# Kernel tuning notes

Hardware: AMD Instinct MI355X
Metric: run time of the kernel (lower is better)

Reference implementation:

```python
"""Hybrid chunk-causal streaming-encoder trunk (DEPTH layers + final RMSNorm).

Even layers: RMSNorm -> one combined input projection whose columns are split
between (A) chunked band attention with a learned clipped relative-position
bias (each 64-frame chunk attends to itself and the previous 8 chunks) and
(B) a gated short depthwise causal convolution; the two outputs are
concatenated and sent through one output projection; residual add.
Odd layers: RMSNorm -> (C) gMLP spatial gating unit over 128-position blocks
with a chunk-causal masked 128x128 position-mixing matrix per channel group;
residual add. Every layer then runs RMSNorm -> dense SwiGLU FFN -> residual.

Input  x: (BATCH, SEQ, D_MODEL) float32
Output  : (BATCH, SEQ, D_MODEL)
"""
import jax, jax.numpy as jnp
from jax import lax

D_MODEL = 2048
BATCH = 4
SEQ = 2048
DEPTH = 4

CHUNK = 64
A_HEAD_DIM = 128
A_WIDTH = D_MODEL // 2
A_HEADS = A_WIDTH // A_HEAD_DIM
A_LEFT_CHUNKS = 8
A_BAND = A_LEFT_CHUNKS + 1
A_MAX_REL = 256
B_WIDTH = D_MODEL - A_WIDTH
CONV_WIDTH = 3
C_BLOCK = 128
C_WIDTH = D_MODEL
C_GROUPS = 8
FFN_HIDDEN = -(-8 * D_MODEL // (3 * 256)) * 256
N_EVEN = (DEPTH + 1) // 2
N_ODD = DEPTH // 2
EPS = 1e-6
NEG_INF = -1e30


def rms_norm(x, g):
    x32 = x.astype(jnp.float32)
    y = x32 * lax.rsqrt(jnp.mean(x32 * x32, axis=-1, keepdims=True) + EPS)
    return (y * g.astype(jnp.float32)).astype(x.dtype)


def layer_norm(x, g, b):
    x32 = x.astype(jnp.float32)
    mu = jnp.mean(x32, axis=-1, keepdims=True)
    xc = x32 - mu
    var = jnp.mean(xc * xc, axis=-1, keepdims=True)
    y = xc * lax.rsqrt(var + EPS) * g.astype(jnp.float32) + b.astype(jnp.float32)
    return y.astype(x.dtype)


def band_attention(q, k, v, rel_bias):
    bsz, seq, heads, dh = q.shape
    nc = seq // CHUNK
    qc = q.reshape(bsz, nc, CHUNK, heads, dh)
    pad = ((0, 0), (A_LEFT_CHUNKS * CHUNK, 0), (0, 0), (0, 0))
    kp = jnp.pad(k, pad).reshape(bsz, nc + A_LEFT_CHUNKS, CHUNK, heads, dh)
    vp = jnp.pad(v, pad).reshape(bsz, nc + A_LEFT_CHUNKS, CHUNK, heads, dh)
    band_idx = jnp.arange(nc)[:, None] + jnp.arange(A_BAND)[None, :]
    kb = kp[:, band_idx].reshape(bsz, nc, A_BAND * CHUNK, heads, dh)
    vb = vp[:, band_idx].reshape(bsz, nc, A_BAND * CHUNK, heads, dh)
    scores = jnp.einsum('bnqhd,bnkhd->bhnqk', qc, kb).astype(jnp.float32) * (dh ** -0.5)
    q_pos = jnp.arange(CHUNK)[:, None] + A_LEFT_CHUNKS * CHUNK
    k_pos = jnp.arange(A_BAND * CHUNK)[None, :]
    rel_idx = jnp.clip(q_pos - k_pos, -A_MAX_REL, A_MAX_REL) + A_MAX_REL
    bias = rel_bias.astype(jnp.float32)[:, rel_idx]
    scores = scores + bias[:, None]
    valid = jnp.repeat(band_idx >= A_LEFT_CHUNKS, CHUNK, axis=1)
    scores = jnp.where(valid[None, None, :, None, :], scores, NEG_INF)
    p = jax.nn.softmax(scores, axis=-1).astype(v.dtype)
    out = jnp.einsum('bhnqk,bnkhd->bnqhd', p, vb)
    return out.reshape(bsz, seq, heads * dh)


def gated_short_conv(b_gate, c_gate, h, conv_w):
    z = c_gate * h
    seq = z.shape[1]
    zp = jnp.pad(z, ((0, 0), (CONV_WIDTH - 1, 0), (0, 0)))
    y = conv_w[0] * zp[:, 0:seq]
    for j in range(1, CONV_WIDTH):
        y = y + conv_w[j] * zp[:, j:j + seq]
    return b_gate * y


def mixer_ab(h, w_in, rel_bias, conv_w, w_out):
    bsz, seq, _ = h.shape
    proj = h @ w_in
    cuts = [A_WIDTH, 2 * A_WIDTH, 3 * A_WIDTH, 3 * A_WIDTH + B_WIDTH, 3 * A_WIDTH + 2 * B_WIDTH]
    q, k, v, b_gate, c_gate, hv = jnp.split(proj, cuts, axis=-1)
    shp = (bsz, seq, A_HEADS, A_HEAD_DIM)
    attn = band_attention(q.reshape(shp), k.reshape(shp), v.reshape(shp), rel_bias)
    conv = gated_short_conv(b_gate, c_gate, hv, conv_w)
    return jnp.concatenate([attn, conv], axis=-1) @ w_out


def mixer_c(h, w_in, ln_g, ln_b, w_s, b_s, w_out):
    bsz, seq, _ = h.shape
    nb = seq // C_BLOCK
    z = jax.nn.gelu(h @ w_in, approximate=False)
    u, v = jnp.split(z, 2, axis=-1)
    v = layer_norm(v, ln_g, ln_b)
    pos = jnp.arange(C_BLOCK)
    mask = (pos[None, :] // CHUNK) <= (pos[:, None] // CHUNK)
    w_m = jnp.where(mask[None], w_s, jnp.zeros_like(w_s))
    vg = v.reshape(bsz, nb, C_BLOCK, C_GROUPS, C_WIDTH // C_GROUPS)
    s = jnp.einsum('gts,bnsgd->bntgd', w_m, vg) + jnp.transpose(b_s)[:, :, None]
    return (u * s.reshape(bsz, seq, C_WIDTH)) @ w_out


def swiglu(h, w_gate, w_up, w_down):
    return (jax.nn.silu(h @ w_gate) * (h @ w_up)) @ w_down


def setup_inputs(seed: int = 0) -> dict:
    key = jax.random.key(seed)
    ks = jax.random.split(key, 17)
    nrm = jax.random.normal
    f32 = jnp.float32
    in_ab = 3 * A_WIDTH + 3 * B_WIDTH
    return {
        'x': nrm(ks[0], (BATCH, SEQ, D_MODEL), f32),
        'mix_norm': 1.0 + 0.02 * nrm(ks[1], (DEPTH, D_MODEL), f32),
        'ab_w_in': nrm(ks[2], (N_EVEN, D_MODEL, in_ab), f32) * D_MODEL ** -0.5,
        'ab_rel_bias': 0.5 * nrm(ks[3], (N_EVEN, A_HEADS, 2 * A_MAX_REL + 1), f32),
        'ab_conv_w': nrm(ks[4], (N_EVEN, CONV_WIDTH, B_WIDTH), f32) * CONV_WIDTH ** -0.5,
        'ab_w_out': nrm(ks[5], (N_EVEN, A_WIDTH + B_WIDTH, D_MODEL), f32) * (A_WIDTH + B_WIDTH) ** -0.5,
        'c_w_in': nrm(ks[6], (N_ODD, D_MODEL, 2 * C_WIDTH), f32) * D_MODEL ** -0.5,
        'c_ln_g': 1.0 + 0.02 * nrm(ks[7], (N_ODD, C_WIDTH), f32),
        'c_ln_b': 0.02 * nrm(ks[8], (N_ODD, C_WIDTH), f32),
        'c_w_s': nrm(ks[9], (N_ODD, C_GROUPS, C_BLOCK, C_BLOCK), f32) * C_BLOCK ** -0.5,
        'c_b_s': 1.0 + 0.02 * nrm(ks[10], (N_ODD, C_GROUPS, C_BLOCK), f32),
        'c_w_out': nrm(ks[11], (N_ODD, C_WIDTH, D_MODEL), f32) * C_WIDTH ** -0.5,
        'ffn_norm': 1.0 + 0.02 * nrm(ks[12], (DEPTH, D_MODEL), f32),
        'ffn_w_gate': nrm(ks[13], (DEPTH, D_MODEL, FFN_HIDDEN), f32) * D_MODEL ** -0.5,
        'ffn_w_up': nrm(ks[14], (DEPTH, D_MODEL, FFN_HIDDEN), f32) * D_MODEL ** -0.5,
        'ffn_w_down': nrm(ks[15], (DEPTH, FFN_HIDDEN, D_MODEL), f32) * FFN_HIDDEN ** -0.5,
        'final_norm': 1.0 + 0.02 * nrm(ks[16], (D_MODEL,), f32),
    }


def reference(x, mix_norm, ab_w_in, ab_rel_bias, ab_conv_w, ab_w_out, c_w_in, c_ln_g, c_ln_b,
              c_w_s, c_b_s, c_w_out, ffn_norm, ffn_w_gate, ffn_w_up, ffn_w_down, final_norm):
    for layer in range(DEPTH):
        i = layer // 2
        h = rms_norm(x, mix_norm[layer])
        if layer % 2 == 0:
            x = x + mixer_ab(h, ab_w_in[i], ab_rel_bias[i], ab_conv_w[i], ab_w_out[i])
        else:
            x = x + mixer_c(h, c_w_in[i], c_ln_g[i], c_ln_b[i], c_w_s[i], c_b_s[i], c_w_out[i])
        h = rms_norm(x, ffn_norm[layer])
        x = x + swiglu(h, ffn_w_gate[layer], ffn_w_up[layer], ffn_w_down[layer])
    return rms_norm(x, final_norm)
```

## Files before the change

kernel.hip:

```cpp
#include <hip/hip_runtime.h>
#include <hip/hip_cooperative_groups.h>
#include <cstdio>
#include <cstdint>
namespace cg = cooperative_groups;
namespace pg8 {
#define PG8_LAS __attribute__((address_space(3)))
typedef unsigned short bf16_t;
typedef short bf16x8 __attribute__((ext_vector_type(8)));
typedef float f32x4 __attribute__((ext_vector_type(4)));
typedef unsigned u32x4 __attribute__((ext_vector_type(4)));
constexpr int BM = 256, BK = 64, HALF = 128, HTB = HALF * BK * 2  , STAGE_BYTES = 8 * HTB, NXCD = 8, WGM = 8;

__host__ __device__ __forceinline__ int lds_byte(int r, int c) { const int st = (r >> 4) * 2 + (c >> 5), rr = r & 15, cc = c & 31, ob = rr * 64 + cc * 2; return st * 1024 + (ob ^ (((ob >> 9) & 1) << 5)); }
__host__ __device__ __forceinline__ void stage_rc(int b, int& R, int& C) { const int st = b / 1024, sb = b % 1024, swz = sb ^ (((sb >> 9) & 1) << 5); R = (st >> 1) * 16 + swz / 64; C = (st & 1) * 32 + (swz % 64) / 2; }
__host__ __device__ __forceinline__ int perm32(int rho) { const int n = rho >> 4, i = rho & 15; return 8 * (i >> 2) + 4 * n + (i & 3); }

struct Unit { int pm, pn; };
struct Gemm { const bf16_t* A; const bf16_t* Bt; int M, N, K; };

struct StaticOrder {
    int nM, nN, nwg, G, c;
    __host__ __device__ void init(int M, int N, int G_, int c_) { nM = M / BM; nN = N / BM; nwg = nM * nN; G = G_; c = c_; }
    __host__ __device__ bool next(int i, Unit& u) const {
        const long L = (long)i * G + c; if (L >= nwg) return false;
        int wgid = (int)L; { const int q = nwg / NXCD, r = nwg % NXCD, xcd = wgid % NXCD, off = wgid / NXCD; wgid = (xcd < r ? xcd * (q + 1) : r * (q + 1) + (xcd - r) * q) + off; }
        const int nig = WGM * nN, gid = wgid / nig, fm = gid * WGM, gsz = (nM - fm) < WGM ? (nM - fm) : WGM;
        u.pm = fm + ((wgid % nig) % gsz); u.pn = (wgid % nig) / gsz; return true;
    }
    __device__ __forceinline__ void a_ready(const Unit&) const {}
    __device__ __forceinline__ void done(const Unit&) const {}
};

typedef float cvt_f32x2 __attribute__((ext_vector_type(2))); typedef __bf16 cvt_bf16x2 __attribute__((ext_vector_type(2)));
__device__ __forceinline__ unsigned cvt_pk_bf16(float lo, float hi) { const cvt_f32x2 v = {lo, hi}; return __builtin_bit_cast(unsigned, __builtin_convertvector(v, cvt_bf16x2)); }
typedef float f32x2 __attribute__((ext_vector_type(2)));
__device__ __forceinline__ f32x2 gelu_pk(f32x2 v) {
    const f32x2 av = __builtin_elementwise_abs(v), d = av * 0.2316418882f + 1.0f;
    f32x2 t; t.x = __builtin_amdgcn_rcpf(d.x); t.y = __builtin_amdgcn_rcpf(d.y);
    f32x2 q = t * 0.5307027145f + (-0.7265760135f); q = q * t + 0.7107068705f; q = q * t + (-0.142248368f); q = q * t + 0.127414796f; q = q * t;
    const f32x2 s = (v * v) * (-0.72134752044f);
    f32x2 e; e.x = __builtin_amdgcn_exp2f(s.x); e.y = __builtin_amdgcn_exp2f(s.y);
    const f32x2 m = v * (q * e), r = v - m;
    f32x2 o; o.x = v.x < 0.f ? m.x : r.x; o.y = v.y < 0.f ? m.y : r.y; return o;
}
constexpr float RMS_EPS = 1e-6f;
__device__ __forceinline__ float row_rs(const float* stats, int row) {
    const f32x4 a = *(const f32x4*)(stats + (size_t)row * 8), b = *(const f32x4*)(stats + (size_t)row * 8 + 4);
    const float s = ((a[0] + a[1]) + (a[2] + a[3])) + ((b[0] + b[1]) + (b[2] + b[3]));
    return __builtin_amdgcn_rsqf(s * (1.0f / 2048.0f) + RMS_EPS);
}
#define RS_LOOKUP() ((u.pm == pm0) ? rstab[ai * HALF + wr * 64 + m * 16 + fr] : row_rs(stats, row))
struct EpiScaleBf16 {
    static constexpr bool PERM = true, AFTER_DRAIN = false;
    bf16_t* O; int ldc; const float* stats; const PG8_LAS float* rstab; int pm0;
    __device__ __forceinline__ void prefill(int tid) const { if (pm0 >= 0 && tid < 256) ((PG8_LAS float*)rstab)[tid] = row_rs(stats, pm0 * BM + tid); }
    __device__ __forceinline__ void operator()(const f32x4 (&acc)[2][2][4][2], const Unit& u, int wr, int wc, int fr, int fq) const {
        const int row0 = u.pm * BM + wr * 64 + fr, col0 = u.pn * BM + wc * 32 + 8 * fq;
#pragma unroll
        for (int ai = 0; ai < 2; ++ai)
#pragma unroll
            for (int m = 0; m < 4; ++m) { const int row = row0 + ai * HALF + m * 16; const float rs = RS_LOOKUP(); bf16_t* rowp = O + (size_t)row * ldc + col0;
#pragma unroll
                for (int bj = 0; bj < 2; ++bj) { const f32x4 v0 = acc[ai][bj][m][0] * rs, v1 = acc[ai][bj][m][1] * rs;
                    u32x4 w; w.x = cvt_pk_bf16(v0[0], v0[1]); w.y = cvt_pk_bf16(v0[2], v0[3]); w.z = cvt_pk_bf16(v1[0], v1[1]); w.w = cvt_pk_bf16(v1[2], v1[3]);
                    *(u32x4*)(rowp + bj * HALF) = w; } }
    }
};
__device__ __forceinline__ float silu_mul(float g, float u) { return g * u * __builtin_amdgcn_rcpf(1.0f + __builtin_amdgcn_exp2f(g * -1.4426950408889634f)); }
struct EpiSwiGLU {
    static constexpr bool PERM = true, AFTER_DRAIN = false;
    bf16_t* O; int ldc; const float* stats; const PG8_LAS float* rstab; int pm0;
    __device__ __forceinline__ void prefill(int tid) const { if (pm0 >= 0 && tid < 256) ((PG8_LAS float*)rstab)[tid] = row_rs(stats, pm0 * BM + tid); }
    __device__ __forceinline__ void operator()(const f32x4 (&acc)[2][2][4][2], const Unit& u, int wr, int wc, int fr, int fq) const {
        const int row0 = u.pm * BM + wr * 64 + fr, col0 = u.pn * HALF + wc * 32 + 8 * fq;
#pragma unroll
        for (int ai = 0; ai < 2; ++ai)
#pragma unroll
            for (int m = 0; m < 4; ++m) { const int row = row0 + ai * HALF + m * 16; const float rs = RS_LOOKUP();
                const f32x4 g0 = acc[ai][0][m][0] * rs, g1 = acc[ai][0][m][1] * rs, u0 = acc[ai][1][m][0] * rs, u1 = acc[ai][1][m][1] * rs;
                u32x4 w; w.x = cvt_pk_bf16(silu_mul(g0[0], u0[0]), silu_mul(g0[1], u0[1])); w.y = cvt_pk_bf16(silu_mul(g0[2], u0[2]), silu_mul(g0[3], u0[3]));
                w.z = cvt_pk_bf16(silu_mul(g1[0], u1[0]), silu_mul(g1[1], u1[1])); w.w = cvt_pk_bf16(silu_mul(g1[2], u1[2]), silu_mul(g1[3], u1[3]));
                *(u32x4*)(O + (size_t)row * ldc + col0) = w; }
    }
};
struct EpiGeluLN {
    static constexpr bool PERM = true, AFTER_DRAIN = false;
    bf16_t* O; int ldc; const float* stats; float* lnp; const PG8_LAS float* rstab; int pm0;
    __device__ __forceinline__ void prefill(int tid) const { if (pm0 >= 0 && tid < 256) ((PG8_LAS float*)rstab)[tid] = row_rs(stats, pm0 * BM + tid); }
    __device__ __forceinline__ void operator()(const f32x4 (&acc)[2][2][4][2], const Unit& u, int wr, int wc, int fr, int fq) const {
        const int row0 = u.pm * BM + wr * 64 + fr, col0 = u.pn * BM + wc * 32 + 8 * fq;
// ... 206 lines not shown
constexpr size_t WS_WD = WS_WGU + 176 * MiB;
constexpr size_t WS_XB = WS_WD + 88 * MiB;
constexpr size_t WS_CAT = WS_XB + 32 * MiB;
constexpr size_t WS_PROJ = WS_CAT + 32 * MiB;
constexpr size_t WS_HID = WS_PROJ + 96 * MiB;
constexpr size_t WS_END = WS_HID + 88 * MiB;

__device__ __forceinline__ float bf_lo(unsigned w) { return __uint_as_float(w << 16); }
__device__ __forceinline__ float bf_hi(unsigned w) { return __uint_as_float(w & 0xffff0000u); }
__device__ __forceinline__ unsigned pk2(float lo, float hi) { return pg8::cvt_pk_bf16(lo, hi); }
__device__ __forceinline__ float wave_sum(float v) {
#pragma unroll
    for (int o = 1; o < 64; o <<= 1) v += __shfl_xor(v, o);
    return v;
}
__device__ __forceinline__ float wave_max(float v) {
#pragma unroll
    for (int o = 1; o < 64; o <<= 1) v = fmaxf(v, __shfl_xor(v, o));
    return v;
}

#ifndef CVT_2D
#define CVT_2D 0
#endif
struct CvtD { const float* W; const float* g; bf16* WT; int K, N, k0, n0, drow0; };
struct CvtV { f32x4 v[16]; float gv; };
__device__ __forceinline__ void cvt_desc(CvtD& d, const float* W, int K, int N, bf16* WT, const float* g, int mode, int item) {
#if CVT_2D
    const int nblk2 = N >> 7, grp = item >> 3, w8 = item & 7, kbg = grp / nblk2, nbg = grp - kbg * nblk2, kb = 4 * kbg + (w8 >> 1), nb = 2 * nbg + (w8 & 1);
#else
    const int nblk = N >> 6, kb = item / nblk, nb = item - kb * nblk;
#endif
    d.W = W; d.g = g; d.WT = WT; d.K = K; d.N = N; d.k0 = kb << 6; d.n0 = nb << 6;
    d.drow0 = mode == 0 ? d.n0 : ((d.n0 >> 7) * 256 + (d.n0 & 127) + (mode == 2 ? 128 : 0));
}
__device__ __forceinline__ void cvt_load(const CvtD& d, CvtV& r, int lane) {
    const int c4 = (lane & 15) * 4, kq = lane >> 4;
    r.gv = d.g ? d.g[d.k0 + lane] : 1.0f;
#pragma unroll
    for (int i = 0; i < 16; ++i) r.v[i] = *(const f32x4*)(d.W + (size_t)(d.k0 + 4 * i + kq) * d.N + d.n0 + c4);
}
__device__ __forceinline__ void cvt_finish(const CvtD& d, const CvtV& r, LAS float* scr, int lane) {
    const int c4 = (lane & 15) * 4, kq = lane >> 4;
#pragma unroll
    for (int i = 0; i < 16; ++i) { const int kk = 4 * i + kq; const float gg = __shfl(r.gv, kk); LAS float* s = scr + kk * 65 + c4;
        s[0] = r.v[i][0] * gg; s[1] = r.v[i][1] * gg; s[2] = r.v[i][2] * gg; s[3] = r.v[i][3] * gg; }
    LDS_WAIT(); asm volatile("" ::: "memory");
    const int c = lane & 7;
#pragma unroll
    for (int p = 0; p < 8; ++p) { const int n = (lane >> 3) + 8 * p; const LAS float* s = scr + (8 * c) * 65 + n;
        v4u o; o.x = pk2(s[0 * 65], s[1 * 65]); o.y = pk2(s[2 * 65], s[3 * 65]); o.z = pk2(s[4 * 65], s[5 * 65]); o.w = pk2(s[6 * 65], s[7 * 65]);
        *(v4u*)(d.WT + (size_t)(d.drow0 + n) * d.K + d.k0 + 8 * c) = o; }
    LDS_WAIT(); asm volatile("" ::: "memory");
}

struct Args { const float* in[17]; float* out; unsigned char* ws; int ph_lo, ph_hi; };
constexpr int TBL_OFF = LDS_BYTES - 256, RSTAB_OFF = 131072;
__device__ __forceinline__ unsigned tbl_u32(LAS unsigned char* lds, int w) { return (unsigned)__builtin_amdgcn_readfirstlane((int)((volatile LAS unsigned*)(lds + TBL_OFF))[w]); }
__device__ __forceinline__ const float* tbl_ptr(LAS unsigned char* lds, int k) { const unsigned lo = tbl_u32(lds, 2 * k), hi = tbl_u32(lds, 2 * k + 1); return (const float*)(((unsigned long long)hi << 32) | lo); }
__device__ __forceinline__ const float* tbl_ptr_g(LAS unsigned char* lds, int k) { const unsigned lo = tbl_u32(lds, 2 * k), hi = tbl_u32(lds, 2 * k + 1); return (const float*)(GAS const float*)(((unsigned long long)hi << 32) | lo); }
#define IN_(k) tbl_ptr(lds, (k))
#define OUT_() ((float*)tbl_ptr(lds, 17))
#define WS_() ((unsigned char*)tbl_ptr(lds, 18))
#define WS_G() ((unsigned char*)tbl_ptr_g(lds, 18))
#define OUT_G() ((float*)tbl_ptr_g(lds, 17))
#define IN_G(k) tbl_ptr_g(lds, (k))

#ifndef CVT_TAIL
#define CVT_TAIL 6144
#endif
constexpr int I_ABIN = 32 * 96, I_SQ = 32 * 32, I_CIN = 32 * 64, I_FF = 32 * 88;
__host__ __device__ constexpr int cvt_layer_items(int L) { return ((L & 1) ? I_CIN : I_ABIN) + I_SQ + 3 * I_FF; }
__device__ __forceinline__ void cvt_layer_desc(CvtD& d, LAS unsigned char* lds, int L, int j) {
    unsigned char* ws = WS_G();
    const int i = L >> 1; const bool even = (L & 1) == 0; const int n_in = even ? I_ABIN : I_CIN;
    if (j < n_in) {
        if (even) cvt_desc(d, IN_G(2) + (size_t)i * DM * NAB, DM, NAB, (bf16*)(ws + WS_WAB_IN) + (size_t)i * NAB * DM, IN_G(1) + (size_t)L * DM, 0, j);
        else cvt_desc(d, IN_G(6) + (size_t)i * DM * NC, DM, NC, (bf16*)(ws + WS_WC_IN) + (size_t)i * NC * DM, IN_G(1) + (size_t)L * DM, 0, j);
        return; }
    j -= n_in;
    if (j < I_SQ) {
        if (even) cvt_desc(d, IN_G(5) + (size_t)i * DM * DM, DM, DM, (bf16*)(ws + WS_WAB_OUT) + (size_t)i * DM * DM, nullptr, 0, j);
        else cvt_desc(d, IN_G(11) + (size_t)i * DM * DM, DM, DM, (bf16*)(ws + WS_WC_OUT) + (size_t)i * DM * DM, nullptr, 0, j);
        return; }
    j -= I_SQ;
    if (j < I_FF) { cvt_desc(d, IN_G(13) + (size_t)L * DM * FFH, DM, FFH, (bf16*)(ws + WS_WGU) + (size_t)L * NGU * DM, IN_G(12) + (size_t)L * DM, 1, j); return; }
    j -= I_FF;
    if (j < I_FF) { cvt_desc(d, IN_G(14) + (size_t)L * DM * FFH, DM, FFH, (bf16*)(ws + WS_WGU) + (size_t)L * NGU * DM, IN_G(12) + (size_t)L * DM, 2, j); return; }
    j -= I_FF;
    cvt_desc(d, IN_G(15) + (size_t)L * FFH * DM, FFH, DM, (bf16*)(ws + WS_WD) + (size_t)L * DM * FFH, nullptr, 0, j);
}
__device__ __forceinline__ void pro_desc(CvtD& d, LAS unsigned char* lds, int it) {
    constexpr int P0 = cvt_layer_items(0), P1 = cvt_layer_items(1) - CVT_TAIL, P2 = cvt_layer_items(2) - CVT_TAIL;
    int r = it, L = 0;
    if (r >= P0) { r -= P0; L = 1; if (r >= P1) { r -= P1; L = 2; if (r >= P2) { r -= P2; L = 3; } } }
    cvt_layer_desc(d, lds, L, r);
}
__device__ __forceinline__ void prologue_phase(LAS unsigned char* lds, int gw, int NGW, int wave, int lane) {
    LAS float* scr = (LAS float*)(lds + wave * 16640);
    constexpr int PTOT = cvt_layer_items(0) + cvt_layer_items(1) + cvt_layer_items(2) + cvt_layer_items(3) - 3 * CVT_TAIL;
    {
        CvtD dA, dB; CvtV vA, vB; int it = gw;
        if (it < PTOT) { pro_desc(dA, lds, it); cvt_load(dA, vA, lane); }
        while (it < PTOT) {
            const int itB = it + NGW; const bool hasB = itB < PTOT;
            if (hasB) { pro_desc(dB, lds, itB); cvt_load(dB, vB, lane); }
            cvt_finish(dA, vA, scr, lane);
            if (!hasB) break;
            const int itA = itB + NGW; const bool hasA = itA < PTOT;
            if (hasA) { pro_desc(dA, lds, itA); cvt_load(dA, vA, lane); }
// ... 44 lines not shown
#pragma unroll
            for (int j = 0; j < 4; ++j) xw[r][j] = xr[64 * j]; } }
#pragma unroll
        for (int r = 0; r < 4; ++r) { const int m = m0 + r * NGW; if (m < MROWS) { f32x4* orow = (f32x4*)(out + (size_t)m * DM);
#pragma unroll
            for (int j = 0; j < 4; ++j) { const v4u w = xw[r][j]; const int c4 = 2 * (lane + 64 * j);
                const f32x4 a = (f32x4){bf_lo(w.x), bf_hi(w.x), bf_lo(w.y), bf_hi(w.y)}, b = (f32x4){bf_lo(w.z), bf_hi(w.z), bf_lo(w.w), bf_hi(w.w)};
                orow[c4] = a * rs[r] * gg[2 * j]; orow[c4 + 1] = b * rs[r] * gg[2 * j + 1]; } } }
    }
}

constexpr int A_TILE = 16384, A_BUF = 2 * A_TILE, A_LT_OFF = 2 * A_BUF, A_LT_BYTES = 10 * 8192;
static_assert(A_LT_OFF + A_LT_BYTES + 2304 <= LDS_BYTES - 256, "attention LDS map");
typedef float f32x16 __attribute__((ext_vector_type(16)));
typedef short s16x4 __attribute__((ext_vector_type(4)));
__device__ __forceinline__ s16x4 lds_tr16(const LAS unsigned char* p) { return __builtin_bit_cast(s16x4, __builtin_amdgcn_ds_read_tr16_b64_v4i16((LAS s16x4*)p)); }
__device__ __forceinline__ float xhalf_max(float v) { auto rr = __builtin_amdgcn_permlane32_swap(__float_as_uint(v), __float_as_uint(v), false, false); return fmaxf(__uint_as_float(rr[0]), __uint_as_float(rr[1])); }
__device__ __forceinline__ float xhalf_sum(float v) { auto rr = __builtin_amdgcn_permlane32_swap(__float_as_uint(v), __float_as_uint(v), false, false); return __uint_as_float(rr[0]) + __uint_as_float(rr[1]); }
#define A_MX3(a, b, c) __builtin_fmaxf(__builtin_fmaxf((a), (b)), (c))
__device__ __forceinline__ void attn_phase(const bf16* PROJ, bf16* CAT, const float* relb, LAS unsigned char* lds, int cu, int G, int tid, int wave, int lane) {
    const float C2 = 0.08838834764831845f * 1.4426950408889634f, ISC = 11.313708498984761f;
    const int q32 = lane & 31, hh = lane >> 5;
    const int drow = lane >> 4, dpos = lane & 15;
    const int koff0 = q32 * 256, koff1 = (32 + q32) * 256, kx = q32 & 15;
    const int g4 = lane >> 4, tq = (lane & 15) >> 2, tp = lane & 3;
    const int vrow = 4 * (g4 >> 1) + tq, vlow = 2 * (g4 & 1) + (tp >> 1), vin = 8 * (tp & 1);
    for (int unit = cu; unit < 256; unit += G) {
        const int bh = (unit & 7) | ((unit >> 6) << 3), qc4 = (unit >> 3) & 7, b = bh >> 3, h = bh & 7;
        const int row0 = b * SEQ + qc4 * 256;
        asm volatile("s_waitcnt vmcnt(0) lgkmcnt(0)" ::: "memory"); __builtin_amdgcn_s_barrier(); asm volatile("" ::: "memory");
        { LAS float* LT = (LAS float*)(lds + A_LT_OFF); LAS float* rb = (LAS float*)(lds + A_LT_OFF + A_LT_BYTES);
          for (int x = tid; x < 513; x += NTHREADS) rb[x] = relb[h * 513 + x];
          asm volatile("s_waitcnt lgkmcnt(0)" ::: "memory"); __builtin_amdgcn_s_barrier(); asm volatile("" ::: "memory");
          for (int x0 = tid; x0 < 10 * 2048; x0 += 8 * NTHREADS) {
              float tv[8];
#pragma unroll
              for (int k = 0; k < 8; ++k) { const int x = x0 + k * NTHREADS, e = x >> 11, rem = x & 2047, rq = rem >> 8, ln = (rem & 255) >> 2, c = rem & 3, r = 4 * rq + c;
                  const int kj = (r & 3) + 8 * ((r & 15) >> 2) + 4 * (ln >> 5) + 32 * (r >> 4); int idx = 32 * e + (ln & 31) + 256 - kj; idx = idx > 512 ? 512 : idx;
                  tv[k] = rb[idx]; }
#pragma unroll
              for (int k = 0; k < 8; ++k) LT[x0 + k * NTHREADS] = tv[k] * ISC; } }
        float bcs = relb[h * 513 + 512] * ISC;
        bf16x8 qf[8];
        { const bf16* qp = PROJ + (size_t)(row0 + 32 * wave + q32) * NAB + h * 128 + 8 * hh;
#pragma unroll
          for (int ds = 0; ds < 8; ++ds) qf[ds] = *(const bf16x8*)(qp + 16 * ds); }
        asm volatile("s_waitcnt vmcnt(0)" ::: "memory");
#pragma unroll
        for (int ds = 0; ds < 8; ++ds) asm volatile("" : "+v"(qf[ds]));
        asm volatile("" : "+v"(bcs));
        const int t0 = qc4 >= 2 ? 0 : 8 - 4 * qc4;
        const int wlo = wave >> 1, whi = wlo + 8;
        const int r0 = 4 * wave + drow, r1 = r0 + 32;
        const bf16* tile0 = PROJ + ((long)(b * SEQ + (4 * qc4 - 8) * 64)) * NAB + 1024 + h * 128;
        const bf16* gk0 = tile0 + (long)r0 * NAB + ((dpos ^ (r0 & 15)) << 3);
        const bf16* gk1 = tile0 + (long)r1 * NAB + ((dpos ^ (r1 & 15)) << 3);
        const bf16* gv0 = tile0 + (long)r0 * NAB + 1024 + ((dpos ^ ((r0 & 3) << 2)) << 3);
        const bf16* gv1 = tile0 + (long)r1 * NAB + 1024 + ((dpos ^ ((r1 & 3) << 2)) << 3);
#define A_DMA(t) do { const long go_ = (long)(t) * 64 * NAB; LAS unsigned char* d_ = lds + ((t) & 1) * A_BUF + wave * 1024; \
            __builtin_amdgcn_global_load_lds((const unsigned*)(gk0 + go_), (LAS unsigned*)(d_), 16, 0, 0); \
            __builtin_amdgcn_global_load_lds((const unsigned*)(gk1 + go_), (LAS unsigned*)(d_ + 8192), 16, 0, 0); \
            __builtin_amdgcn_global_load_lds((const unsigned*)(gv0 + go_), (LAS unsigned*)(d_ + A_TILE), 16, 0, 0); \
            __builtin_amdgcn_global_load_lds((const unsigned*)(gv1 + go_), (LAS unsigned*)(d_ + A_TILE + 8192), 16, 0, 0); } while (0)
        A_DMA(t0);
        float mx = -1e30f, lsum = 0.f;
        f32x16 o[4];
#pragma unroll
        for (int db = 0; db < 4; ++db)
#pragma unroll
            for (int r = 0; r < 16; ++r) o[db][r] = 0.f;
        for (int t = t0; t < 12; ++t) {
            asm volatile("s_waitcnt vmcnt(0) lgkmcnt(0)" ::: "memory"); __builtin_amdgcn_s_barrier(); asm volatile("" ::: "memory");
            if (t + 1 < 12) A_DMA(t + 1);
            if (t >= wlo && t <= whi) {
// ... 52 lines not shown
                    a.x = pk2(p0[8 * s2 + 0], p0[8 * s2 + 1]); a.y = pk2(p0[8 * s2 + 2], p0[8 * s2 + 3]); a.z = pk2(p0[8 * s2 + 4], p0[8 * s2 + 5]); a.w = pk2(p0[8 * s2 + 6], p0[8 * s2 + 7]);
                    c.x = pk2(p1[8 * s2 + 0], p1[8 * s2 + 1]); c.y = pk2(p1[8 * s2 + 2], p1[8 * s2 + 3]); c.z = pk2(p1[8 * s2 + 4], p1[8 * s2 + 5]); c.w = pk2(p1[8 * s2 + 6], p1[8 * s2 + 7]);
                    pf[s2] = __builtin_bit_cast(bf16x8, a); pf[2 + s2] = __builtin_bit_cast(bf16x8, c);
                }
                asm volatile("s_waitcnt lgkmcnt(0)" ::: "memory"); __builtin_amdgcn_sched_barrier(0);
#pragma unroll
                for (int ks = 0; ks < 4; ++ks)
#pragma unroll
                    for (int db = 0; db < 4; ++db) {
                        const s16x4 lo = vlo[db][ks], hi = vhi[db][ks];
                        const bf16x8 vf = (bf16x8){lo[0], lo[1], lo[2], lo[3], hi[0], hi[1], hi[2], hi[3]};
                        o[db] = __builtin_amdgcn_mfma_f32_32x32x16_bf16(vf, pf[ks], o[db], 0, 0, 0);
                    }
                __builtin_amdgcn_sched_barrier(0);
            }
        }
#undef A_DMA
        const float inv = 1.0f / xhalf_sum(lsum);
        bf16* op = CAT + (size_t)(row0 + 32 * wave + q32) * DM + h * 128 + 8 * hh;
#pragma unroll
        for (int db = 0; db < 4; ++db)
#pragma unroll
            for (int rq = 0; rq < 4; rq += 2) {
                unsigned ax = pk2(o[db][4 * rq] * inv, o[db][4 * rq + 1] * inv), ay = pk2(o[db][4 * rq + 2] * inv, o[db][4 * rq + 3] * inv);
                unsigned bx = pk2(o[db][4 * rq + 4] * inv, o[db][4 * rq + 5] * inv), by = pk2(o[db][4 * rq + 6] * inv, o[db][4 * rq + 7] * inv);
                { auto r = __builtin_amdgcn_permlane32_swap(ax, bx, false, false); ax = r[0]; bx = r[1]; }
                { auto r = __builtin_amdgcn_permlane32_swap(ay, by, false, false); ay = r[0]; by = r[1]; }
                v4u w; w.x = ax; w.y = ay; w.z = bx; w.w = by;
                *(v4u*)(op + 32 * db + 8 * rq) = w; }
    }
    asm volatile("s_waitcnt vmcnt(0) lgkmcnt(0)" ::: "memory"); __builtin_amdgcn_s_barrier(); asm volatile("" ::: "memory");
}

__device__ __forceinline__ void conv_unpack_mul(const v4u a, const v4u b, float (&z)[8]) {
    z[0] = bf_lo(a.x) * bf_lo(b.x); z[1] = bf_hi(a.x) * bf_hi(b.x); z[2] = bf_lo(a.y) * bf_lo(b.y); z[3] = bf_hi(a.y) * bf_hi(b.y);
    z[4] = bf_lo(a.z) * bf_lo(b.z); z[5] = bf_hi(a.z) * bf_hi(b.z); z[6] = bf_lo(a.w) * bf_lo(b.w); z[7] = bf_hi(a.w) * bf_hi(b.w);
}
__device__ __forceinline__ void conv_phase(const bf16* PROJ, bf16* CAT, const float* cw  , int gtid, int nthr) {
    for (int idx = gtid; idx < (MROWS / 8) * 128; idx += nthr) {
        const int c8 = (idx & 127) * 8, r0 = (idx >> 7) * 8, t0 = r0 & 2047;
        float w[3][8];
#pragma unroll
        for (int j = 0; j < 3; ++j) { const f32x4 a = *(const f32x4*)(cw + j * 1024 + c8), b = *(const f32x4*)(cw + j * 1024 + c8 + 4);
            w[j][0] = a[0]; w[j][1] = a[1]; w[j][2] = a[2]; w[j][3] = a[3]; w[j][4] = b[0]; w[j][5] = b[1]; w[j][6] = b[2]; w[j][7] = b[3]; }
        v4u cg_[10], hv_[10], bg_[8];
#pragma unroll
        for (int k = 0; k < 10; ++k) { const int rr = r0 - 2 + k;
            if (k >= 2 || t0 > 0) { const bf16* row = PROJ + (size_t)rr * NAB; cg_[k] = *(const v4u*)(row + 4096 + c8); hv_[k] = *(const v4u*)(row + 5120 + c8); }
            else { cg_[k] = (v4u){0u, 0u, 0u, 0u}; hv_[k] = (v4u){0u, 0u, 0u, 0u}; } }
#pragma unroll
        for (int k = 0; k < 8; ++k) bg_[k] = *(const v4u*)(PROJ + (size_t)(r0 + k) * NAB + 3072 + c8);
        float z2[8], z1[8], z0[8];
        conv_unpack_mul(cg_[0], hv_[0], z2); conv_unpack_mul(cg_[1], hv_[1], z1);
#pragma unroll
        for (int k = 0; k < 8; ++k) {
            conv_unpack_mul(cg_[k + 2], hv_[k + 2], z0);
            float y[8];
#pragma unroll
            for (int e = 0; e < 8; ++e) y[e] = w[0][e] * z2[e] + w[1][e] * z1[e] + w[2][e] * z0[e];
            const v4u bg = bg_[k];
            v4u o; o.x = pk2(y[0] * bf_lo(bg.x), y[1] * bf_hi(bg.x)); o.y = pk2(y[2] * bf_lo(bg.y), y[3] * bf_hi(bg.y));
            o.z = pk2(y[4] * bf_lo(bg.z), y[5] * bf_hi(bg.z)); o.w = pk2(y[6] * bf_lo(bg.w), y[7] * bf_hi(bg.w));
            *(v4u*)(CAT + (size_t)(r0 + k) * DM + 1024 + c8) = o;
#pragma unroll
            for (int e = 0; e < 8; ++e) { z2[e] = z1[e]; z1[e] = z0[e]; }
        }
    }
}

constexpr int G_WP = 136, G_VP = 260;
constexpr int G_W_OFF = 0, G_V_OFF = 128 * G_WP * 2, G_ST_OFF = G_V_OFF + 128 * G_VP * 2;
__device__ __forceinline__ void gmlp_phase(const bf16* Z, bf16* US, const float* lnp, const float* w_s, const float* b_s, const float* ln_g, const float* ln_b,
                                           LAS unsigned char* lds, int cu, int G, int tid, int wave, int lane) {
    LAS bf16* wl = (LAS bf16*)(lds + G_W_OFF); LAS bf16* vl = (LAS bf16*)(lds + G_V_OFF); LAS float* st = (LAS float*)(lds + G_ST_OFF);
    const int fr = lane & 15, fq = lane >> 4;
    for (int unit = cu; unit < 512; unit += G) {
        const int nb = unit >> 3, g = unit & 7, row0 = nb * 128, ch0 = g * 256;
        { f32x4 wv[8];
#pragma unroll
          for (int p = 0; p < 8; ++p) { const int idx = tid + 512 * p, t = idx >> 5, s4 = (idx & 31) * 4; wv[p] = *(const f32x4*)(w_s + ((size_t)g * 128 + t) * 128 + s4); }
#pragma unroll
          for (int p = 0; p < 8; ++p) { const int idx = tid + 512 * p, t = idx >> 5, s4 = (idx & 31) * 4; f32x4 w = wv[p];
            if ((s4 >> 6) > (t >> 6)) w = (f32x4){0.f, 0.f, 0.f, 0.f};
            v2u o; o.x = pk2(w[0], w[1]); o.y = pk2(w[2], w[3]); *(LAS v2u*)(wl + t * G_WP + s4) = o; } }
        if (tid < 128) { const f32x4* p4 = (const f32x4*)(lnp + (size_t)(row0 + tid) * 64); float s = 0.f, q = 0.f;
#pragma unroll
            for (int j = 0; j < 16; ++j) { const f32x4 a = p4[j]; s += a[0] + a[2]; q += a[1] + a[3]; }
            const float mean = s * (1.0f / 2048.0f), var = q * (1.0f / 2048.0f) - mean * mean;
            st[tid * 2] = mean; st[tid * 2 + 1] = __builtin_amdgcn_rsqf(var + EPS); }
// ... 107 lines not shown
        }
    }
    __syncthreads();
}

constexpr int CW_BAR = 1024;
__global__ void __launch_bounds__(NTHREADS, 2) mega_fwd(Args args_unused) {
    extern __shared__ __attribute__((aligned(16))) unsigned char lds_raw[];
    LAS unsigned char* lds = (LAS unsigned char*)lds_raw;
    cg::grid_group grid = cg::this_grid();
    if ((int)threadIdx.x < (int)(sizeof(Args) / 4)) ((LAS unsigned*)(lds + TBL_OFF))[threadIdx.x] = ((const unsigned*)__builtin_amdgcn_kernarg_segment_ptr())[threadIdx.x];
    if (threadIdx.x >= 40 && threadIdx.x < 48) ((LAS unsigned*)(lds + TBL_OFF))[threadIdx.x] = 0u;
    LDS_WAIT(); __syncthreads();
    if (threadIdx.x == 0) { unsigned* bar0 = (unsigned*)(WS_() + WS_CTL) + CW_BAR; (void)xb_add(&bar0[XB_XCNT(xb_xcc_id())], 1u); }
    LAS unsigned char* const lds_base = lds;
    const int lo = (int)tbl_u32(lds, 38), hi = (int)tbl_u32(lds, 39);
    for (int ph = lo; ph < hi; ++ph) {
        int tid = threadIdx.x; asm volatile("" : "+v"(tid));
        int cu = blockIdx.x; asm volatile("" : "+s"(cu));
        int G = gridDim.x; asm volatile("" : "+s"(G));
        unsigned ldso = 0; asm volatile("" : "+s"(ldso)); LAS unsigned char* lds = lds_base + ldso;
        const int lane = tid & 63, wave = __builtin_amdgcn_readfirstlane(tid >> 6);
        const int gw = cu * NWAVES + wave, NGW = G * NWAVES;
        if (ph == 0) { prologue_phase(lds, gw, NGW, wave, lane); }
        else if (ph == 21) { final_phase(OUT_G(), (const bf16*)(WS_G() + WS_XB), (const float*)(WS_G() + WS_STATS), IN_G(16), gw, NGW, lane); }
        else {
            const int l = (ph - 1) / 5, s = (ph - 1) % 5, i = l >> 1; const bool even = (l & 1) == 0;
#define WSP_G(T, off) ((T*)(WS_G() + (off)))
#define WSP_F(T, off) ((T*)(WS_() + (off)))
            if (s == 0 && even) {
                pg8::Gemm g{WSP_G(bf16, WS_XB), WSP_G(const bf16, WS_WAB_IN) + (size_t)i * NAB * DM, MROWS, NAB, DM}; pg8::StaticOrder S; S.init(MROWS, NAB, G, cu);
                const float* stats = WSP_G(const float, WS_STATS);
                int pm0; { pg8::Unit u0_; pm0 = S.next(0, u0_) ? u0_.pm : -1; }
                pg8::EpiScaleBf16 E{WSP_G(bf16, WS_PROJ), NAB, stats, (const LAS float*)(lds + RSTAB_OFF), pm0};
                pg8::gemm_phase<pg8::EpiScaleBf16, pg8::StaticOrder, PG8_ALIGN, PG8_SP2>(lds, g, S, E, tid);
            } else if (s == 0) {
                pg8::Gemm g{WSP_G(bf16, WS_XB), WSP_G(const bf16, WS_WC_IN) + (size_t)i * NC * DM, MROWS, NC, DM}; pg8::StaticOrder S; S.init(MROWS, NC, G, cu);
                const float* stats = WSP_G(const float, WS_STATS);
                int pm0; { pg8::Unit u0_; pm0 = S.next(0, u0_) ? u0_.pm : -1; }
                pg8::EpiGeluLN E{WSP_G(bf16, WS_PROJ), NC, stats, WSP_G(float, WS_LNP), (const LAS float*)(lds + RSTAB_OFF), pm0};
                pg8::gemm_phase<pg8::EpiGeluLN, pg8::StaticOrder, PG8_ALIGN, PG8_SP2>(lds, g, S, E, tid);
            } else if (s == 1 && even) {
                attn_phase(WSP_F(const bf16, WS_PROJ), WSP_F(bf16, WS_CAT), IN_(3) + (size_t)i * 8 * 513, lds, cu, G, tid, wave, lane);
                conv_phase(WSP_G(const bf16, WS_PROJ), WSP_G(bf16, WS_CAT), IN_G(4) + (size_t)i * 3 * 1024, cu * NTHREADS + tid, G * NTHREADS);
            } else if (s == 1) {
                gmlp_phase(WSP_G(const bf16, WS_PROJ), WSP_G(bf16, WS_CAT), WSP_G(const float, WS_LNP), IN_G(9) + (size_t)i * 8 * 128 * 128, IN_G(10) + (size_t)i * 8 * 128, IN_G(7) + (size_t)i * DM, IN_G(8) + (size_t)i * DM, lds, cu, G, tid, wave, lane);
            } else if (s == 3) {
                pg8::Gemm g{WSP_G(bf16, WS_XB), WSP_G(const bf16, WS_WGU) + (size_t)l * NGU * DM, MROWS, NGU, DM}; pg8::StaticOrder S; S.init(MROWS, NGU, G, cu);
                const float* stats = WSP_G(const float, WS_STATS);
                int pm0; { pg8::Unit u0_; pm0 = S.next(0, u0_) ? u0_.pm : -1; }
                pg8::EpiSwiGLU E{WSP_G(bf16, WS_HID), FFH, stats, (const LAS float*)(lds + RSTAB_OFF), pm0};
                pg8::gemm_phase<pg8::EpiSwiGLU, pg8::StaticOrder, PG8_ALIGN, PG8_SP2>(lds, g, S, E, tid);
                if (CVT_TAIL > 0 && l < 3 && cu >= 128 && G == 256) cvt_tail(lds, l + 1, cu, wave, lane);
            } else {
                unsigned char* wsg = WS_G();
                const bf16* Aop = s == 2 ? (const bf16*)(wsg + WS_CAT) : (const bf16*)(wsg + WS_HID); const int K = s == 2 ? DM : FFH;
                const bf16* Bop = s == 4 ? (const bf16*)(wsg + WS_WD) + (size_t)l * DM * FFH : (even ? (const bf16*)(wsg + WS_WAB_OUT) + (size_t)i * DM * DM : (const bf16*)(wsg + WS_WC_OUT) + (size_t)i * DM * DM);
                float* outp = (float*)(GAS float*)nullptr;
                pg8::Gemm g{Aop, Bop, MROWS, DM, K}; pg8::StaticOrder S; S.init(MROWS, DM, G, cu);
                pg8::EpiResidual E{(bf16*)(wsg + WS_XB), outp, (float*)(wsg + WS_STATS), DM};
                pg8::gemm_phase<pg8::EpiResidual, pg8::StaticOrder, false, PG8_SP2>(lds, g, S, E, tid);
            }
        }
        if (ph + 1 < hi) {
            if (hi > 64) grid.sync();
            else {    XcdBarrier xb_; xb_.bar = (unsigned*)(WS_() + WS_CTL) + CW_BAR; xb_.x = xb_xcc_id(); xb_.st = (volatile LAS unsigned*)(lds_base + TBL_OFF + 160); xcd_barrier(xb_); }
        }
// ... 32 lines not shown
```

Measured before the change: 3.051 ms.

## Fuse conv gate multiply into input-projection GEMM epilogue via interleaved weights

The AB input-projection weights are repacked so the conv gate and value columns for each 128-wide slice sit side by side in one 256-wide tile. The GEMM epilogue then multiplies the two halves and writes one product column block instead of two separate outputs. The conv phase loads a single pre-multiplied stream instead of two. The attention bias table fill loop is also simplified from a manual batched load/store to a plain unrolled loop. This cuts projection write traffic and conv read traffic, but it depends on the layout of the other PROJ columns staying consistent with the new indexing.

```diff
diff --git a/kernel.hip b/kernel.hip
--- a/kernel.hip
+++ b/kernel.hip
@@ -52,10 +52,20 @@
 #define RS_LOOKUP() ((u.pm == pm0) ? rstab[ai * HALF + wr * 64 + m * 16 + fr] : row_rs(stats, row))
 struct EpiScaleBf16 {
     static constexpr bool PERM = true, AFTER_DRAIN = false;
-    bf16_t* O; int ldc; const float* stats; const PG8_LAS float* rstab; int pm0;
+    bf16_t* O; int ldc; const float* stats; const PG8_LAS float* rstab; int pm0; int zpn;
     __device__ __forceinline__ void prefill(int tid) const { if (pm0 >= 0 && tid < 256) ((PG8_LAS float*)rstab)[tid] = row_rs(stats, pm0 * BM + tid); }
     __device__ __forceinline__ void operator()(const f32x4 (&acc)[2][2][4][2], const Unit& u, int wr, int wc, int fr, int fq) const {
         const int row0 = u.pm * BM + wr * 64 + fr, col0 = u.pn * BM + wc * 32 + 8 * fq;
+        if (zpn >= 0 && u.pn >= zpn) {
+            const int colz = zpn * BM + (u.pn - zpn) * HALF + wc * 32 + 8 * fq;
+#pragma unroll
+            for (int ai = 0; ai < 2; ++ai)
+#pragma unroll
+                for (int m = 0; m < 4; ++m) { const int row = row0 + ai * HALF + m * 16; const float rs = RS_LOOKUP(); const float rs2 = rs * rs;
+                    const f32x4 p0 = acc[ai][0][m][0] * acc[ai][1][m][0] * rs2, p1 = acc[ai][0][m][1] * acc[ai][1][m][1] * rs2;
+                    u32x4 w; w.x = cvt_pk_bf16(p0[0], p0[1]); w.y = cvt_pk_bf16(p0[2], p0[3]); w.z = cvt_pk_bf16(p1[0], p1[1]); w.w = cvt_pk_bf16(p1[2], p1[3]);
+                    *(u32x4*)(O + (size_t)row * ldc + colz) = w; }
+            return; }
 #pragma unroll
         for (int ai = 0; ai < 2; ++ai)
 #pragma unroll
@@ -328,7 +338,9 @@
     const int nblk = N >> 6, kb = item / nblk, nb = item - kb * nblk;
 #endif
     d.W = W; d.g = g; d.WT = WT; d.K = K; d.N = N; d.k0 = kb << 6; d.n0 = nb << 6;
-    d.drow0 = mode == 0 ? d.n0 : ((d.n0 >> 7) * 256 + (d.n0 & 127) + (mode == 2 ? 128 : 0));
+    d.drow0 = mode == 0 ? d.n0
+            : mode == 3 ? (d.n0 < 4096 ? d.n0 : d.n0 < 5120 ? 4096 + ((d.n0 - 4096) >> 7) * 256 + ((d.n0 - 4096) & 127) : 4096 + ((d.n0 - 5120) >> 7) * 256 + 128 + ((d.n0 - 5120) & 127))
+            : ((d.n0 >> 7) * 256 + (d.n0 & 127) + (mode == 2 ? 128 : 0));
 }
 __device__ __forceinline__ void cvt_load(const CvtD& d, CvtV& r, int lane) {
     const int c4 = (lane & 15) * 4, kq = lane >> 4;
@@ -371,7 +383,7 @@
     unsigned char* ws = WS_G();
     const int i = L >> 1; const bool even = (L & 1) == 0; const int n_in = even ? I_ABIN : I_CIN;
     if (j < n_in) {
-        if (even) cvt_desc(d, IN_G(2) + (size_t)i * DM * NAB, DM, NAB, (bf16*)(ws + WS_WAB_IN) + (size_t)i * NAB * DM, IN_G(1) + (size_t)L * DM, 0, j);
+        if (even) cvt_desc(d, IN_G(2) + (size_t)i * DM * NAB, DM, NAB, (bf16*)(ws + WS_WAB_IN) + (size_t)i * NAB * DM, IN_G(1) + (size_t)L * DM, 3, j);
         else cvt_desc(d, IN_G(6) + (size_t)i * DM * NC, DM, NC, (bf16*)(ws + WS_WC_IN) + (size_t)i * NC * DM, IN_G(1) + (size_t)L * DM, 0, j);
         return; }
     j -= n_in;
@@ -482,14 +494,10 @@
         { LAS float* LT = (LAS float*)(lds + A_LT_OFF); LAS float* rb = (LAS float*)(lds + A_LT_OFF + A_LT_BYTES);
           for (int x = tid; x < 513; x += NTHREADS) rb[x] = relb[h * 513 + x];
           asm volatile("s_waitcnt lgkmcnt(0)" ::: "memory"); __builtin_amdgcn_s_barrier(); asm volatile("" ::: "memory");
-          for (int x0 = tid; x0 < 10 * 2048; x0 += 8 * NTHREADS) {
-              float tv[8];
-#pragma unroll
-              for (int k = 0; k < 8; ++k) { const int x = x0 + k * NTHREADS, e = x >> 11, rem = x & 2047, rq = rem >> 8, ln = (rem & 255) >> 2, c = rem & 3, r = 4 * rq + c;
-                  const int kj = (r & 3) + 8 * ((r & 15) >> 2) + 4 * (ln >> 5) + 32 * (r >> 4); int idx = 32 * e + (ln & 31) + 256 - kj; idx = idx > 512 ? 512 : idx;
-                  tv[k] = rb[idx]; }
-#pragma unroll
-              for (int k = 0; k < 8; ++k) LT[x0 + k * NTHREADS] = tv[k] * ISC; } }
+#pragma unroll 4
+          for (int x = tid; x < 10 * 2048; x += NTHREADS) { const int e = x >> 11, rem = x & 2047, rq = rem >> 8, ln = (rem & 255) >> 2, c = rem & 3, r = 4 * rq + c;
+              const int kj = (r & 3) + 8 * ((r & 15) >> 2) + 4 * (ln >> 5) + 32 * (r >> 4); int idx = 32 * e + (ln & 31) + 256 - kj; idx = idx > 512 ? 512 : idx;
+              LT[x] = rb[idx] * ISC; } }
         float bcs = relb[h * 513 + 512] * ISC;
         bf16x8 qf[8];
         { const bf16* qp = PROJ + (size_t)(row0 + 32 * wave + q32) * NAB + h * 128 + 8 * hh;
@@ -608,9 +616,8 @@
     asm volatile("s_waitcnt vmcnt(0) lgkmcnt(0)" ::: "memory"); __builtin_amdgcn_s_barrier(); asm volatile("" ::: "memory");
 }
 
-__device__ __forceinline__ void conv_unpack_mul(const v4u a, const v4u b, float (&z)[8]) {
-    z[0] = bf_lo(a.x) * bf_lo(b.x); z[1] = bf_hi(a.x) * bf_hi(b.x); z[2] = bf_lo(a.y) * bf_lo(b.y); z[3] = bf_hi(a.y) * bf_hi(b.y);
-    z[4] = bf_lo(a.z) * bf_lo(b.z); z[5] = bf_hi(a.z) * bf_hi(b.z); z[6] = bf_lo(a.w) * bf_lo(b.w); z[7] = bf_hi(a.w) * bf_hi(b.w);
+__device__ __forceinline__ void conv_unpack(const v4u a, float (&z)[8]) {
+    z[0] = bf_lo(a.x); z[1] = bf_hi(a.x); z[2] = bf_lo(a.y); z[3] = bf_hi(a.y); z[4] = bf_lo(a.z); z[5] = bf_hi(a.z); z[6] = bf_lo(a.w); z[7] = bf_hi(a.w);
 }
 __device__ __forceinline__ void conv_phase(const bf16* PROJ, bf16* CAT, const float* cw  , int gtid, int nthr) {
     for (int idx = gtid; idx < (MROWS / 8) * 128; idx += nthr) {
@@ -619,18 +626,18 @@
 #pragma unroll
         for (int j = 0; j < 3; ++j) { const f32x4 a = *(const f32x4*)(cw + j * 1024 + c8), b = *(const f32x4*)(cw + j * 1024 + c8 + 4);
             w[j][0] = a[0]; w[j][1] = a[1]; w[j][2] = a[2]; w[j][3] = a[3]; w[j][4] = b[0]; w[j][5] = b[1]; w[j][6] = b[2]; w[j][7] = b[3]; }
-        v4u cg_[10], hv_[10], bg_[8];
+        v4u zz_[10], bg_[8];
 #pragma unroll
         for (int k = 0; k < 10; ++k) { const int rr = r0 - 2 + k;
-            if (k >= 2 || t0 > 0) { const bf16* row = PROJ + (size_t)rr * NAB; cg_[k] = *(const v4u*)(row + 4096 + c8); hv_[k] = *(const v4u*)(row + 5120 + c8); }
-            else { cg_[k] = (v4u){0u, 0u, 0u, 0u}; hv_[k] = (v4u){0u, 0u, 0u, 0u}; } }
+            if (k >= 2 || t0 > 0) zz_[k] = *(const v4u*)(PROJ + (size_t)rr * NAB + 4096 + c8);
+            else zz_[k] = (v4u){0u, 0u, 0u, 0u}; }
 #pragma unroll
         for (int k = 0; k < 8; ++k) bg_[k] = *(const v4u*)(PROJ + (size_t)(r0 + k) * NAB + 3072 + c8);
         float z2[8], z1[8], z0[8];
-        conv_unpack_mul(cg_[0], hv_[0], z2); conv_unpack_mul(cg_[1], hv_[1], z1);
+        conv_unpack(zz_[0], z2); conv_unpack(zz_[1], z1);
 #pragma unroll
         for (int k = 0; k < 8; ++k) {
-            conv_unpack_mul(cg_[k + 2], hv_[k + 2], z0);
+            conv_unpack(zz_[k + 2], z0);
             float y[8];
 #pragma unroll
             for (int e = 0; e < 8; ++e) y[e] = w[0][e] * z2[e] + w[1][e] * z1[e] + w[2][e] * z0[e];
@@ -804,7 +811,7 @@
                 pg8::Gemm g{WSP_G(bf16, WS_XB), WSP_G(const bf16, WS_WAB_IN) + (size_t)i * NAB * DM, MROWS, NAB, DM}; pg8::StaticOrder S; S.init(MROWS, NAB, G, cu);
                 const float* stats = WSP_G(const float, WS_STATS);
                 int pm0; { pg8::Unit u0_; pm0 = S.next(0, u0_) ? u0_.pm : -1; }
-                pg8::EpiScaleBf16 E{WSP_G(bf16, WS_PROJ), NAB, stats, (const LAS float*)(lds + RSTAB_OFF), pm0};
+                pg8::EpiScaleBf16 E{WSP_G(bf16, WS_PROJ), NAB, stats, (const LAS float*)(lds + RSTAB_OFF), pm0, 16};
                 pg8::gemm_phase<pg8::EpiScaleBf16, pg8::StaticOrder, PG8_ALIGN, PG8_SP2>(lds, g, S, E, tid);
             } else if (s == 0) {
                 pg8::Gemm g{WSP_G(bf16, WS_XB), WSP_G(const bf16, WS_WC_IN) + (size_t)i * NC * DM, MROWS, NC, DM}; pg8::StaticOrder S; S.init(MROWS, NC, G, cu);
```

Result: no change. 3.011 ms, median of 2 (-1.3%).
